# Kernel tuning notes

Measured on AMD Instinct MI355X. Metric: run time of the kernel, lower is better.

## Reference

```python
"""Two consecutive layers of an interleaved hybrid trunk for a diffusion / flow-matching
generator over latent tokens, with the context as an un-noised prefix of the same trunk.
Layer i uses token mixer (i mod 2): 0 = bidirectional S5 diagonal state-space layer,
1 = multi-scale 2-D pooling mixer. Each mixer branch is Mamba-style widened: one combined
input projection gives the branch input u and a SiLU gate path z (both D_INNER wide); the
gated branch output goes through one output projection into an adaLN-gated residual add.

Inputs:  x (BATCH, SEQ, D_MODEL), c (BATCH, D_MODEL), ctx (BATCH, CTX_LEN, D_MODEL),
         c_ctx (D_MODEL,), parameters stacked over layers / over layers of one mixer type.
Output:  (BATCH, SEQ, D_MODEL) latent stream after the final RMSNorm.
"""
import math
import jax, jax.numpy as jnp
from jax import lax


D_MODEL = 4096
BATCH = 2
SEQ = 8192
DEPTH = 2

CTX_LEN = 256
GRID_W = 64
N_MIXERS = 2
EXPAND = 2
D_INNER = EXPAND * D_MODEL
S5_GROUP = 16
S5_STATE = 64
S5_GROUPS = D_INNER // S5_GROUP
S5_CHUNK = 128
DT_MIN = 1e-3
DT_MAX = 1e-1
POOL_WINDOWS = (2, 4, 8, 16)
POOL_GROUPS = len(POOL_WINDOWS)
POOL_DIM = D_INNER // POOL_GROUPS
N_S5 = (DEPTH + 1) // 2
N_POOL = DEPTH // 2
RMS_EPS = 1e-6


def rmsnorm(x, w):
    xf = x.astype(jnp.float32)
    y = xf * lax.rsqrt(jnp.mean(xf * xf, axis=-1, keepdims=True) + RMS_EPS)
    return (y * w.astype(jnp.float32)).astype(x.dtype)


def adaln(cond, w, b):
    m = jax.nn.silu(cond) @ w + b
    return jnp.split(m, 3, axis=-1)


def s5_discretize(lam_re, lam_im, log_step, b_re, b_im, c_re, c_im):
    f32 = lambda a: a.astype(jnp.float32)
    lam = lax.complex(f32(lam_re), f32(lam_im))
    dt = jnp.exp(f32(log_step))[:, None]
    lam_bar = jnp.exp(lam * dt)
    b = lax.complex(f32(b_re), f32(b_im))
    b_bar = ((lam_bar - 1.0) / lam)[..., None] * b
    cm = lax.complex(f32(c_re), f32(c_im))
    return lam_bar, b_bar, cm


def _linear_recurrence(e1, e2):
    a1, b1 = e1
    a2, b2 = e2
    return a1 * a2, a2 * b1 + b2


def s5_scan(u, h0, lam_bar, b_bar, cm, reverse):
    bsz, length, _ = u.shape
    chunk = min(S5_CHUNK, length)
    n_chunks = length // chunk
    uf = u.astype(jnp.float32)
    if reverse:
        uf = uf[:, ::-1]
    ub = uf.reshape(bsz, n_chunks, chunk, S5_GROUPS, S5_GROUP).transpose(1, 0, 2, 3, 4)

    def step(h, u_blk):
        bu = jnp.einsum('gpj,btgj->btgp', b_bar, u_blk.astype(jnp.complex64))
        bu = bu.at[:, 0].add(lam_bar * h)
        a = jnp.broadcast_to(lam_bar, bu.shape)
        _, s = lax.associative_scan(_linear_recurrence, (a, bu), axis=1)
        y = jnp.einsum('gjp,btgp->btgj', cm, s).real
        return s[:, -1], y

    h_final, ys = lax.scan(step, h0, ub)
    y = ys.transpose(1, 0, 2, 3, 4).reshape(bsz, length, D_INNER)
    if reverse:
        y = y[:, ::-1]
    return y, h_final


def s5_bidirectional(u, uc, lam_re, lam_im, log_step, b_re, b_im, c_re, c_im):
    y_lat = 0.0
    y_ctx = 0.0
    for d, rev in enumerate((False, True)):
        lam_bar, b_bar, cm = s5_discretize(lam_re[d], lam_im[d], log_step[d],
                                           b_re[d], b_im[d], c_re[d], c_im[d])
        h0 = jnp.zeros((u.shape[0], S5_GROUPS, S5_STATE), jnp.complex64)
        yc, hc = s5_scan(uc, h0, lam_bar, b_bar, cm, rev)
        yl, _ = s5_scan(u, hc, lam_bar, b_bar, cm, rev)
        y_lat = y_lat + yl
        y_ctx = y_ctx + yc
    return y_lat, y_ctx


def s5_readout(y_scan, u, d_skip, w_glu, b_glu):
    y = y_scan + d_skip.astype(jnp.float32) * u.astype(jnp.float32)
    y = jax.nn.gelu(y).astype(u.dtype)
    return y * jax.nn.sigmoid(y @ w_glu + b_glu)


def window_bounds(n, w):
    pos = jnp.arange(n)
    return jnp.clip(pos - w // 2, 0, n), jnp.clip(pos + w - w // 2, 0, n)


def pool_group_deltas(u, on_grid):
    uf = u.astype(jnp.float32)
    bsz, length, _ = uf.shape
    deltas = []
    if on_grid:
        rows = length // GRID_W
        g = uf.reshape(bsz, rows, GRID_W, D_INNER)
        sat = jnp.pad(jnp.cumsum(jnp.cumsum(g, axis=1), axis=2), ((0, 0), (1, 0), (1, 0), (0, 0)))
        for k, w in enumerate(POOL_WINDOWS):
            s = sat[..., k * POOL_DIM:(k + 1) * POOL_DIM]
            r_lo, r_hi = window_bounds(rows, w)
            c_lo, c_hi = window_bounds(GRID_W, w)
            corner = lambda ri, ci: s[:, ri][:, :, ci]
            total = corner(r_hi, c_hi) - corner(r_lo, c_hi) - corner(r_hi, c_lo) + corner(r_lo, c_lo)
            count = ((r_hi - r_lo)[:, None] * (c_hi - c_lo)[None, :]).astype(jnp.float32)
            mean = (total / count[None, :, :, None]).reshape(bsz, length, POOL_DIM)
            deltas.append(mean - uf[..., k * POOL_DIM:(k + 1) * POOL_DIM])
    else:
        p = jnp.pad(jnp.cumsum(uf, axis=1), ((0, 0), (1, 0), (0, 0)))
        for k, w in enumerate(POOL_WINDOWS):
            sl = slice(k * POOL_DIM, (k + 1) * POOL_DIM)
            lo, hi = window_bounds(length, w)
            mean = (p[:, hi, sl] - p[:, lo, sl]) / (hi - lo).astype(jnp.float32)[None, :, None]
            deltas.append(mean - uf[..., sl])
    return deltas


def pool_mixer(u, on_grid, w_groups, scale):
    deltas = pool_group_deltas(u, on_grid)
    y = jnp.concatenate([d.astype(u.dtype) @ w_groups[k] for k, d in enumerate(deltas)], axis=-1)
    return y * scale


def setup_inputs(seed: int = 0) -> dict:
    key = jax.random.key(seed)
    ks = jax.random.split(key, 24)
    nrm = jax.random.normal
    G, P, J, E, D = S5_GROUPS, S5_STATE, S5_GROUP, D_INNER, D_MODEL
    lam_im_init = jnp.pi * jnp.arange(P, dtype=jnp.float32)
    return {
        'x': nrm(ks[0], (BATCH, SEQ, D), jnp.float32),
        'c': nrm(ks[1], (BATCH, D), jnp.float32),
        'ctx': nrm(ks[2], (BATCH, CTX_LEN, D), jnp.float32),
        'c_ctx': nrm(ks[3], (D,), jnp.float32),
        'norm_w': 1.0 + 0.01 * nrm(ks[4], (DEPTH, D), jnp.float32),
        'w_ada': nrm(ks[5], (DEPTH, D, 3 * D), jnp.float32) * D ** -0.5,
        'b_ada': 0.01 * nrm(ks[6], (DEPTH, 3 * D), jnp.float32),
        'w_in': nrm(ks[7], (DEPTH, D, 2 * E), jnp.float32) * D ** -0.5,
        'w_out': nrm(ks[8], (DEPTH, E, D), jnp.float32) * E ** -0.5,
        's5_lam_re': -0.5 + 0.01 * nrm(ks[9], (N_S5, 2, G, P), jnp.float32),
        's5_lam_im': lam_im_init + 0.01 * nrm(ks[10], (N_S5, 2, G, P), jnp.float32),
        's5_log_step': jax.random.uniform(ks[11], (N_S5, 2, G), jnp.float32,
                                          minval=math.log(DT_MIN), maxval=math.log(DT_MAX)),
        's5_b_re': nrm(ks[12], (N_S5, 2, G, P, J), jnp.float32) * (2 * J) ** -0.5,
        's5_b_im': nrm(ks[13], (N_S5, 2, G, P, J), jnp.float32) * (2 * J) ** -0.5,
        's5_c_re': nrm(ks[14], (N_S5, 2, G, J, P), jnp.float32) * P ** -0.5,
        's5_c_im': nrm(ks[15], (N_S5, 2, G, J, P), jnp.float32) * P ** -0.5,
        's5_d': nrm(ks[16], (N_S5, E), jnp.float32),
        's5_w_glu': nrm(ks[17], (N_S5, E, E), jnp.float32) * E ** -0.5,
        's5_b_glu': 0.01 * nrm(ks[18], (N_S5, E), jnp.float32),
        'pool_w': nrm(ks[19], (N_POOL, POOL_GROUPS, POOL_DIM, POOL_DIM), jnp.float32) * POOL_DIM ** -0.5,
        'pool_scale': 1.0 + 0.02 * nrm(ks[20], (N_POOL, E), jnp.float32),
        'final_norm_w': 1.0 + 0.01 * nrm(ks[21], (D,), jnp.float32),
    }


def reference(x, c, ctx, c_ctx, norm_w, w_ada, b_ada, w_in, w_out,
              s5_lam_re, s5_lam_im, s5_log_step, s5_b_re, s5_b_im, s5_c_re, s5_c_im,
              s5_d, s5_w_glu, s5_b_glu, pool_w, pool_scale, final_norm_w):
    for i in range(DEPTH):
        kind = i % N_MIXERS
        j = i // N_MIXERS
        ctx_later = any(l % N_MIXERS == 0 for l in range(i + 1, DEPTH))
        shift, scale, gate = adaln(c, w_ada[i], b_ada[i])
        h = rmsnorm(x, norm_w[i]) * (1.0 + scale[:, None]) + shift[:, None]
        u, z = jnp.split(h @ w_in[i], 2, axis=-1)
        if kind == 0 or ctx_later:
            shift_c, scale_c, gate_c = adaln(c_ctx, w_ada[i], b_ada[i])
            hc = rmsnorm(ctx, norm_w[i]) * (1.0 + scale_c) + shift_c
            uc, zc = jnp.split(hc @ w_in[i], 2, axis=-1)
        if kind == 0:
            y_lat_scan, y_ctx_scan = s5_bidirectional(
                u, uc, s5_lam_re[j], s5_lam_im[j], s5_log_step[j],
                s5_b_re[j], s5_b_im[j], s5_c_re[j], s5_c_im[j])
            y_lat = s5_readout(y_lat_scan, u, s5_d[j], s5_w_glu[j], s5_b_glu[j])
            if ctx_later:
                y_ctx = s5_readout(y_ctx_scan, uc, s5_d[j], s5_w_glu[j], s5_b_glu[j])
        else:
            y_lat = pool_mixer(u, True, pool_w[j], pool_scale[j])
            if ctx_later:
                y_ctx = pool_mixer(uc, False, pool_w[j], pool_scale[j])
        x = x + gate[:, None] * ((y_lat * jax.nn.silu(z)) @ w_out[i])
        if ctx_later:
            ctx = ctx + gate_c * ((y_ctx * jax.nn.silu(zc)) @ w_out[i])
    return rmsnorm(x, final_norm_w)
```

## Files before the change

### kernel.hip

```cpp
#include <hip/hip_runtime.h>
#include <cstdio>
#include <cstdint>

#ifndef MK_N_LAUNCHES
#define MK_N_LAUNCHES 1
#endif
constexpr int N_PHASES = 12;

constexpr int DM = 4096, NB = 2, SEQ = 8192, CTXL = 256, EI = 8192, NG = 512, NP = 64, NJ = 16;
constexpr int M = NB * SEQ;
constexpr int MC = NB * CTXL;
constexpr int MT = M + MC;
constexpr float RMS_EPS = 1e-6f;
constexpr int NWAVES = 8;
constexpr int NGEMM_P2 = 216;

constexpr size_t MiB = 1u << 20;
constexpr size_t WS_CTL = 0, CTL_ZERO_BYTES = 64 * 1024;
constexpr size_t WS_MODP = 1 * MiB;
constexpr size_t WS_S5B = 2 * MiB;
constexpr size_t WS_S5C = 10 * MiB;
constexpr size_t WS_S5K = 18 * MiB;
constexpr size_t WS_S5L = 20 * MiB;
constexpr size_t WS_WIN0 = 24 * MiB, WS_WIN1 = 152 * MiB, WS_WGLU = 280 * MiB, WS_WOUT0 = 408 * MiB, WS_WOUT1 = 472 * MiB, WS_WPOOL = 536 * MiB;
// ... 76 lines not shown
        return;
    }
    const int nwg = nM * nN; int wgid = L;
    { const int q = nwg / NXCD, r = nwg % NXCD, xcd = wgid % NXCD, off = wgid / NXCD; wgid = (xcd < r ? xcd * (q + 1) : r * (q + 1) + (xcd - r) * q) + off; }
    const int nig = WGM * nN, gid = wgid / nig, fm = gid * WGM, gsz = (nM - fm) < WGM ? (nM - fm) : WGM;
    pm = fm + ((wgid % nig) % gsz); pn = (wgid % nig) / gsz;
}
struct StaticOrder {
    int nM, nN, G, c;
    __device__ __forceinline__ bool next(int i, Unit& u) const { const int L = i * G + c; if (L >= nM * nN) return false; static_unit(L, nM, nN, u.pm, u.pn); u.grp = 0; return true; }
};
struct CtxOrder {
    int G, c;
    __device__ __forceinline__ bool next(int i, Unit& u) const { const int L = i * G + c; if (L >= 256) return false; const int cu = L >> 2; u.grp = L & 3; u.pm = 64 + (cu >> 5); u.pn = cu & 31; return true; }
};
struct PoolOrder {
    int G, c;
    __device__ __forceinline__ bool next(int i, Unit& u) const { const int L = i * G + c; if (L >= 2048) return false; u.grp = L >> 9; static_unit(L & 511, 64, 8, u.pm, u.pn); return true; }
};

template <bool Q8>
struct EpiInProj {
    static constexpr bool PERM = true, I8 = Q8;
    bf16* U; bf16* SZ; int gm; const float* rowscale; const float* qr;
    __device__ __forceinline__ void operator()(const f32x4 (&acc)[2][2][4][2], const Unit& u, int wr, int wc, int fr, int fq) const {
        const int row0 = u.pm * BM + wr * 64 + fr; const bool isz = u.pn >= 32;
        bf16* base = isz ? SZ : U; const int col0 = (isz ? u.pn - 32 : u.pn) * BM + wc * 32 + 8 * fq;
        const bool g_ = gm && !isz;
#pragma unroll
        for (int ai = 0; ai < 2; ++ai)
#pragma unroll
            for (int m = 0; m < 4; ++m) { const int row = row0 + ai * HALF + m * 16;
                bf16* rowp = g_ ? base + ((size_t)((row >> 13) * NG + (col0 >> 4)) * SEQ + (row & (SEQ - 1))) * 16 + (col0 & 15) : base + (size_t)row * EI + col0;
                const int bjs = g_ ? 8 * SEQ * 16 : HALF;
                float dq = 1.0f; if (Q8) dq = rowscale[(size_t)row * 32] * (qr[0] * (1.0f / ::Q8));
#pragma unroll
                for (int bj = 0; bj < 2; ++bj) { f32x4 v0 = acc[ai][bj][m][0], v1 = acc[ai][bj][m][1];
                    if (Q8) { const i32x4 q0 = __builtin_bit_cast(i32x4, v0), q1 = __builtin_bit_cast(i32x4, v1);
                        v0 = (f32x4){(float)q0[0], (float)q0[1], (float)q0[2], (float)q0[3]} * dq; v1 = (f32x4){(float)q1[0], (float)q1[1], (float)q1[2], (float)q1[3]} * dq; }
                    if (isz) {
#pragma unroll
                        for (int j = 0; j < 4; ++j) { v0[j] = silu_f(v0[j]); v1[j] = silu_f(v1[j]); } }
                    u32x4 w; w.x = cvt_pk_bf16(v0[0], v0[1]); w.y = cvt_pk_bf16(v0[2], v0[3]); w.z = cvt_pk_bf16(v1[0], v1[1]); w.w = cvt_pk_bf16(v1[2], v1[3]);
                    if (isz) __builtin_nontemporal_store(w, (u32x4*)(rowp + (size_t)bj * bjs)); else *(u32x4*)(rowp + (size_t)bj * bjs) = w; }
                asm volatile("" ::: "memory"); }
    }
};
template <bool Q8>
struct EpiCtx {
    static constexpr bool PERM = false, I8 = Q8;
    float* P; const float* rowscale; const float* qr;
    __device__ __forceinline__ void operator()(const f32x4 (&acc)[2][2][4][2], const Unit& u, int wr, int wc, int fr, int fq) const {
        const int row0 = (u.pm - 64) * BM + wr * 64 + fr, col0 = u.pn * BM + wc * 32 + 4 * fq; float* base = P + (size_t)u.grp * MC * EI;
#pragma unroll
        for (int ai = 0; ai < 2; ++ai)
#pragma unroll
            for (int m = 0; m < 4; ++m) { const int row = row0 + ai * HALF + m * 16; float* rowp = base + (size_t)row * EI + col0;
                float dq = 1.0f; if (Q8) dq = rowscale[(size_t)(M + row) * 32] * (qr[0] * (1.0f / ::Q8));
#pragma unroll
                for (int bj = 0; bj < 2; ++bj)
#pragma unroll
                    for (int n = 0; n < 2; ++n) { f32x4 v = acc[ai][bj][m][n];
                        if (Q8) { const i32x4 q = __builtin_bit_cast(i32x4, v); v = (f32x4){(float)q[0], (float)q[1], (float)q[2], (float)q[3]} * dq; }
                        *(f32x4*)(rowp + bj * HALF + n * 16) = v; } }
    }
};
struct EpiGlu {
    static constexpr bool PERM = true, I8 = true;
    const bf16* YA; const bf16* SZ; bf16* V; const float* bias; const float* qr;
    __device__ __forceinline__ void operator()(const f32x4 (&acc)[2][2][4][2], const Unit& u, int wr, int wc, int fr, int fq) const {
        const int row0 = u.pm * BM + wr * 64 + fr, col0 = u.pn * BM + wc * 32 + 8 * fq;
        const float GATE_DEQ = YA8_R * qr[1] * (1.0f / (::Q8 * ::Q8));
        f32x4 bv[2][2];
#pragma unroll
        for (int bj = 0; bj < 2; ++bj)
#pragma unroll
            for (int n = 0; n < 2; ++n) bv[bj][n] = *(const f32x4*)(bias + col0 + bj * HALF + 4 * n);
#pragma unroll
        for (int ai = 0; ai < 2; ++ai)
#pragma unroll
            for (int m = 0; m < 4; ++m) { const int row = row0 + ai * HALF + m * 16; const size_t off = (size_t)row * EI + col0;
                const size_t offy = ((size_t)((row >> 13) * NG + (col0 >> 4)) * SEQ + (row & (SEQ - 1))) * 16 + (col0 & 15);
#pragma unroll
                for (int bj = 0; bj < 2; ++bj) { const u32x4 yv = __builtin_nontemporal_load((const u32x4*)(YA + offy + (size_t)bj * 8 * SEQ * 16)), zv = __builtin_nontemporal_load((const u32x4*)(SZ + off + bj * HALF));
                    const i32x4 q0 = __builtin_bit_cast(i32x4, acc[ai][bj][m][0]), q1 = __builtin_bit_cast(i32x4, acc[ai][bj][m][1]);
                    const f32x4 g0 = (f32x4){(float)q0[0], (float)q0[1], (float)q0[2], (float)q0[3]} * GATE_DEQ + bv[bj][0], g1 = (f32x4){(float)q1[0], (float)q1[1], (float)q1[2], (float)q1[3]} * GATE_DEQ + bv[bj][1];
                    float o[8];
                    o[0] = bf_lo(yv.x) * bf_lo(zv.x) * fast_sigmoid(g0[0]); o[1] = bf_hi(yv.x) * bf_hi(zv.x) * fast_sigmoid(g0[1]);
                    o[2] = bf_lo(yv.y) * bf_lo(zv.y) * fast_sigmoid(g0[2]); o[3] = bf_hi(yv.y) * bf_hi(zv.y) * fast_sigmoid(g0[3]);
                    o[4] = bf_lo(yv.z) * bf_lo(zv.z) * fast_sigmoid(g1[0]); o[5] = bf_hi(yv.z) * bf_hi(zv.z) * fast_sigmoid(g1[1]);
                    o[6] = bf_lo(yv.w) * bf_lo(zv.w) * fast_sigmoid(g1[2]); o[7] = bf_hi(yv.w) * bf_hi(zv.w) * fast_sigmoid(g1[3]);
                    u32x4 w; w.x = cvt_pk_bf16(o[0], o[1]); w.y = cvt_pk_bf16(o[2], o[3]); w.z = cvt_pk_bf16(o[4], o[5]); w.w = cvt_pk_bf16(o[6], o[7]);
                    *(u32x4*)(V + off + bj * HALF) = w; } }
    }
};
struct EpiPool {
    static constexpr bool PERM = true, I8 = false;
    const bf16* SZ; bf16* V; const float* scale;
    __device__ __forceinline__ void operator()(const f32x4 (&acc)[2][2][4][2], const Unit& u, int wr, int wc, int fr, int fq) const {
        const int row0 = u.pm * BM + wr * 64 + fr, col0 = u.grp * 2048 + u.pn * BM + wc * 32 + 8 * fq;
        f32x4 sv[2][2];
#pragma unroll
        for (int bj = 0; bj < 2; ++bj)
#pragma unroll
            for (int n = 0; n < 2; ++n) sv[bj][n] = *(const f32x4*)(scale + col0 + bj * HALF + 4 * n);
#pragma unroll
        for (int ai = 0; ai < 2; ++ai)
#pragma unroll
            for (int m = 0; m < 4; ++m) { const size_t off = (size_t)(row0 + ai * HALF + m * 16) * EI + col0;
#pragma unroll
                for (int bj = 0; bj < 2; ++bj) { const u32x4 zv = __builtin_nontemporal_load((const u32x4*)(SZ + off + bj * HALF));
                    const f32x4 g0 = acc[ai][bj][m][0] * sv[bj][0], g1 = acc[ai][bj][m][1] * sv[bj][1];
                    u32x4 w; w.x = cvt_pk_bf16(g0[0] * bf_lo(zv.x), g0[1] * bf_hi(zv.x)); w.y = cvt_pk_bf16(g0[2] * bf_lo(zv.y), g0[3] * bf_hi(zv.y));
                    w.z = cvt_pk_bf16(g1[0] * bf_lo(zv.z), g1[1] * bf_hi(zv.z)); w.w = cvt_pk_bf16(g1[2] * bf_lo(zv.w), g1[3] * bf_hi(zv.w));
                    *(u32x4*)(V + off + bj * HALF) = w; } }
    }
};
template <bool BASE_BF16>
struct EpiOut {
    static constexpr bool PERM = true, I8 = false;
    const void* base; bf16* out; const float* gp0; const float* gp1; const float* gb;
    __device__ __forceinline__ void operator()(const f32x4 (&acc)[2][2][4][2], const Unit& u, int wr, int wc, int fr, int fq) const {
        const int row0 = u.pm * BM + wr * 64 + fr, col0 = u.pn * BM + wc * 32 + 8 * fq; const int b = u.pm >> 5;
        f32x4 gv[2][2];
#pragma unroll
        for (int bj = 0; bj < 2; ++bj)
#pragma unroll
            for (int n = 0; n < 2; ++n) { const int c = col0 + bj * HALF + 4 * n;
                gv[bj][n] = *(const f32x4*)(gp0 + b * 12288 + 8192 + c) + *(const f32x4*)(gp1 + b * 12288 + 8192 + c) + *(const f32x4*)(gb + c); }
#pragma unroll
        for (int ai = 0; ai < 2; ++ai)
#pragma unroll
            for (int m = 0; m < 4; ++m) { const size_t off = (size_t)(row0 + ai * HALF + m * 16) * DM + col0;
#pragma unroll
                for (int bj = 0; bj < 2; ++bj) {
                    f32x4 b0, b1;
                    if (BASE_BF16) { const u32x4 bw = *(const u32x4*)((const bf16*)base + off + bj * HALF); b0 = (f32x4){bf_lo(bw.x), bf_hi(bw.x), bf_lo(bw.y), bf_hi(bw.y)}; b1 = (f32x4){bf_lo(bw.z), bf_hi(bw.z), bf_lo(bw.w), bf_hi(bw.w)}; }
                    else { b0 = __builtin_nontemporal_load((const f32x4*)((const float*)base + off + bj * HALF)); b1 = __builtin_nontemporal_load((const f32x4*)((const float*)base + off + bj * HALF + 4)); }
                    const f32x4 o0 = b0 + gv[bj][0] * acc[ai][bj][m][0], o1 = b1 + gv[bj][1] * acc[ai][bj][m][1];
                    u32x4 w; w.x = cvt_pk_bf16(o0[0], o0[1]); w.y = cvt_pk_bf16(o0[2], o0[3]); w.z = cvt_pk_bf16(o1[0], o1[1]); w.w = cvt_pk_bf16(o1[2], o1[3]);
                    *(u32x4*)(out + off + bj * HALF) = w; }
                if (m & 1) asm volatile("" ::: "memory"); }
    }
};

template <class Epi, class Sched>
__device__ __forceinline__ void gemm_phase(PG8_LAS unsigned char* lds, const Gemm g, const Sched& S, const Epi& E, int wave_) {
    const int wid = wave_, lane = lane_id_asm(), tid = wid * 64 + lane, wr = wid >> 2, wc = wid & 3, fr = lane & 15, fq = lane >> 4;
    const int K = g.K, nt = K / BK;
    unsigned voffA[2], voffB[2];
#pragma unroll
    for (int i = 0; i < 2; ++i) { int R, C; stage_rc(tid * 16 + i * 8192, R, C); const int Rb = Epi::PERM ? ((R & ~31) + perm32(R & 31)) : R;
        voffA[i] = g.a_gm == 2 ? (unsigned)(((C >> 3) * SEQ + R) * 16) : g.a_gm ? (unsigned)(((C >> 4) * SEQ + R) * 32 + (C & 15) * 2) : (unsigned)(R * g.lda + C) * 2u; voffB[i] = (unsigned)(Rb * g.ldb + C) * 2u; }
    const int gmb = g.a_gm == 2 ? 16 : 32;
    const size_t kstep = (size_t)(BK * 2), kstepA = g.a_gm ? (size_t)(128 / gmb) * SEQ * gmb : kstep;
    const size_t hsA = g.a_gm ? (size_t)HALF * gmb : (size_t)HALF * g.lda * 2, hsB = (size_t)HALF * g.ldb * 2;
#define PG8_PANEL_A(u_) (g.a_gm ? (const char*)g.A + ((size_t)((u_).pm >> 5) * NG * SEQ + (size_t)((u_).pm & 31) * BM) * gmb : (const char*)(g.A + (size_t)(u_).grp * g.a_gs) + (size_t)(u_).pm * 2 * hsA)
    const unsigned ldsw = (unsigned)wid * 1024u;
    const int aoff = lds_byte(wr * 64 + fr, fq * 8), boff = lds_byte(wc * 32 + fr, fq * 8);
#define PG8_SA(b, h) (((b) * 2 + (h)) * HTB)
#define PG8_SB(b, h) ((4 + (b) * 2 + (h)) * HTB)
#define PG8_STAGE(bufoff, gbase, voff) do { _Pragma("unroll") for (int _i = 0; _i < 2; ++_i) \
        __builtin_amdgcn_global_load_lds((const unsigned*)((const char*)(gbase) + (voff)[_i]), (PG8_LAS unsigned*)(lds + (bufoff) + ldsw + _i * 8192), 16, 0, 0); } while (0)
#define PG8_LD2(off_) __builtin_shufflevector(*(const PG8_LAS i32x4*)(lds + (off_)), *(const PG8_LAS i32x4*)(lds + (off_) + 1024), 0, 1, 2, 3, 4, 5, 6, 7)
#define PG8_LDA(dst, b, h) do { _Pragma("unroll") for (int m = 0; m < 4; ++m) dst[m] = PG8_LD2(PG8_SA(b, h) + aoff + m * 2048); } while (0)
#define PG8_LDB(dst, b, h) do { _Pragma("unroll") for (int n = 0; n < 2; ++n) dst[n] = PG8_LD2(PG8_SB(b, h) + boff + n * 2048); } while (0)
#define PG8_HALF(x_, k_) __builtin_bit_cast(bf16x8, __builtin_shufflevector((x_), (x_), 4 * (k_), 4 * (k_) + 1, 4 * (k_) + 2, 4 * (k_) + 3))
#define PG8_HALFI(x_, k_) __builtin_shufflevector((x_), (x_), 4 * (k_), 4 * (k_) + 1, 4 * (k_) + 2, 4 * (k_) + 3)
#define PG8_MMA(ai, bj, At, Bt) do { __builtin_amdgcn_s_setprio(1); \
        if constexpr (Epi::I8) { _Pragma("unroll") for (int m = 0; m < 4; ++m) _Pragma("unroll") for (int n = 0; n < 2; ++n) { \
            i32x4 c_ = __builtin_bit_cast(i32x4, acc[ai][bj][m][n]); \
            c_ = __builtin_amdgcn_mfma_i32_16x16x64_i8(PG8_HALFI(Bt[n], 0), PG8_HALFI(At[m], 0), c_, 0, 0, 0); \
            c_ = __builtin_amdgcn_mfma_i32_16x16x64_i8(PG8_HALFI(Bt[n], 1), PG8_HALFI(At[m], 1), c_, 0, 0, 0); \
            acc[ai][bj][m][n] = __builtin_bit_cast(f32x4, c_); } } \
        else { _Pragma("unroll") for (int m = 0; m < 4; ++m) _Pragma("unroll") for (int n = 0; n < 2; ++n) { \
            acc[ai][bj][m][n] = __builtin_amdgcn_mfma_f32_16x16x32_bf16(PG8_HALF(Bt[n], 0), PG8_HALF(At[m], 0), acc[ai][bj][m][n], 0, 0, 0); \
            acc[ai][bj][m][n] = __builtin_amdgcn_mfma_f32_16x16x32_bf16(PG8_HALF(Bt[n], 1), PG8_HALF(At[m], 1), acc[ai][bj][m][n], 0, 0, 0); } } \
        __builtin_amdgcn_s_setprio(0); } while (0)
#define PG8_WAIT_V(n) asm volatile("s_waitcnt vmcnt(" #n ")" ::: "memory")
#define PG8_WAIT_L(n) asm volatile("s_waitcnt lgkmcnt(" #n ")" ::: "memory")
#define PG8_BAR __builtin_amdgcn_s_barrier()
#define PG8_SCHED __builtin_amdgcn_sched_barrier(0)
    Unit cur, nxt; int ui = 0;
    if (!S.next(0, cur)) return;
    f32x4 acc[2][2][4][2];
#pragma unroll
    for (int a = 0; a < 2; ++a)
#pragma unroll
        for (int b = 0; b < 2; ++b)
#pragma unroll
            for (int m = 0; m < 4; ++m)
#pragma unroll
                for (int n = 0; n < 2; ++n) acc[a][b][m][n] = (f32x4){0.f, 0.f, 0.f, 0.f};
    i32x8 At[4], B0[2], B1[2];
    const char* cA = PG8_PANEL_A(cur); const char* cB = (const char*)(g.Bt + (size_t)cur.grp * g.b_gs) + (size_t)cur.pn * 2 * hsB;
    PG8_STAGE(PG8_SB(0, 0), cB, voffB); PG8_STAGE(PG8_SB(0, 1), cB + hsB, voffB); PG8_STAGE(PG8_SA(0, 0), cA, voffA); PG8_STAGE(PG8_SA(0, 1), cA + hsA, voffA);
    if (wr == 1) PG8_BAR;
    PG8_WAIT_V(2); PG8_BAR;
    PG8_STAGE(PG8_SB(1, 0), cB + kstep, voffB); PG8_STAGE(PG8_SA(1, 0), cA + kstepA, voffA); PG8_STAGE(PG8_SB(1, 1), cB + hsB + kstep, voffB); PG8_STAGE(PG8_SA(1, 1), cA + kstepA + hsA, voffA);
    PG8_WAIT_V(0); PG8_BAR;
    for (;;) {
        const bool has_next = S.next(ui + 1, nxt);
        const char* nA = has_next ? PG8_PANEL_A(nxt) : cA; const char* nB = has_next ? (const char*)(g.Bt + (size_t)nxt.grp * g.b_gs) + (size_t)nxt.pn * 2 * hsB : cB;
#define PG8_WAIT_V0 do { if (t == 0) PG8_WAIT_V(24); else PG8_WAIT_V(8); } while (0)
#pragma clang loop unroll(disable)
        for (int t = 0; t < nt; t += 2) {
            const bool last = (t == nt - 2);
            const char* a1 = cA + (size_t)(t + 1) * kstepA;
            const char* a2 = last ? nA : cA + (size_t)(t + 2) * kstepA; const char* b2 = last ? nB : cB + (size_t)(t + 2) * kstep;
            const char* a3 = a2 + kstepA; const char* b3 = b2 + kstep;
            PG8_LDB(B0, 0, 0); PG8_LDB(B1, 0, 1); PG8_SCHED; PG8_LDA(At, 0, 0); if (t != 0) PG8_STAGE(PG8_SA(1, 1), a1 + hsA, voffA);
            PG8_WAIT_V0; PG8_WAIT_L(0); PG8_BAR; PG8_MMA(0, 0, At, B0); PG8_MMA(0, 1, At, B1); PG8_BAR; PG8_SCHED;
            PG8_LDA(At, 0, 1); PG8_STAGE(PG8_SB(0, 0), b2, voffB); PG8_STAGE(PG8_SB(0, 1), b2 + hsB, voffB); PG8_STAGE(PG8_SA(0, 0), a2, voffA);
            PG8_WAIT_V0; PG8_WAIT_L(0); PG8_BAR; PG8_MMA(1, 0, At, B0); PG8_MMA(1, 1, At, B1); PG8_BAR; PG8_SCHED;
            PG8_LDB(B0, 1, 0); PG8_LDB(B1, 1, 1); PG8_SCHED; PG8_LDA(At, 1, 0); PG8_STAGE(PG8_SA(0, 1), a2 + hsA, voffA);
            PG8_WAIT_V0; PG8_WAIT_L(0); PG8_BAR; PG8_MMA(0, 0, At, B0); PG8_MMA(0, 1, At, B1); PG8_BAR; PG8_SCHED;
            PG8_LDA(At, 1, 1); PG8_STAGE(PG8_SB(1, 0), b3, voffB); PG8_STAGE(PG8_SB(1, 1), b3 + hsB, voffB); PG8_STAGE(PG8_SA(1, 0), a3, voffA);
            PG8_WAIT_V(8); PG8_WAIT_L(0); PG8_BAR; PG8_MMA(1, 0, At, B0); PG8_MMA(1, 1, At, B1); PG8_BAR; PG8_SCHED;
        }
        PG8_STAGE(PG8_SA(1, 1), nA + kstepA + hsA, voffA);
        if (wr == 0) PG8_BAR;
// ... 62 lines not shown
    }
    nloc = mine > 0u ? mine : 1u; nx = cnt > 0u ? cnt : 1u;
}
__device__ __forceinline__ void xcd_barrier(const XcdBarrier& b) {
    asm volatile("s_waitcnt vmcnt(0)" ::: "memory");
    __syncthreads();
    if (threadIdx.x == 0) {
        unsigned* bar = b.bar;
        __builtin_amdgcn_s_waitcnt(0);
        unsigned nloc = b.st[0], nx = b.st[1];
        if (nloc == 0u) { xcd_barrier_complete(bar, b.x, nloc, nx); b.st[0] = nloc; b.st[1] = nx; }
        const unsigned old = xb_add(&bar[XB_XSUB(b.x)], 1u);
        const unsigned gen = old / nloc;
        if (old + 1u == (gen + 1u) * nloc) {
            __builtin_amdgcn_fence(__ATOMIC_RELEASE, "agent");
            asm volatile("s_waitcnt vmcnt(0)" ::: "memory");
            const unsigned og = xb_add(&bar[XB_TOP], 1u);
            const unsigned tg = og / nx;
            if (og + 1u == (tg + 1u) * nx) xb_add(&bar[XB_TOPGEN], 1u);
            else XB_SPIN(xb_ld(&bar[XB_TOPGEN]) == tg, bar);
            __builtin_amdgcn_fence(__ATOMIC_ACQUIRE, "agent");
            xb_add(&bar[XB_XGEN(b.x)], 1u);
            asm volatile("s_waitcnt vmcnt(0)" ::: "memory");
        } else {
            XB_SPIN(xb_ld(&bar[XB_XGEN(b.x)]) == gen, bar);
            __builtin_amdgcn_fence(__ATOMIC_ACQUIRE, "agent");
            asm volatile("s_waitcnt vmcnt(0)" ::: "memory");
        }
    }
    __syncthreads();
}

struct Args {
    const float *x, *c, *ctx, *c_ctx, *norm_w, *w_ada, *b_ada, *w_in, *w_out;
    const float *lam_re, *lam_im, *log_step, *b_re, *b_im, *c_re, *c_im, *s5_d, *w_glu, *b_glu, *pool_w, *pool_scale, *final_norm_w;
    float* out; unsigned char* ws; int ph_lo, ph_hi;
};
struct Ctx {
    LAS unsigned char* lds; int tid, lane, wave, G, wg;
};

__device__ __forceinline__ void p0_transpose_item(const float* W, int K, int N, bf16* WT, LAS float* scr, int item, int lane) {
    const int nblk = N / 32, kb = item / nblk, nb = item % nblk, k0 = 64 * kb, n0 = 32 * nb;
    float ld[32];
#pragma unroll
    for (int i = 0; i < 32; ++i) ld[i] = __builtin_nontemporal_load(W + (size_t)(k0 + 2 * i + (lane >> 5)) * N + n0 + (lane & 31));
#pragma unroll
    for (int i = 0; i < 32; ++i) scr[(2 * i + (lane >> 5)) * 33 + (lane & 31)] = ld[i];
    asm volatile("s_waitcnt lgkmcnt(0)" ::: "memory");
    const int c = lane & 7;
#pragma unroll
    for (int j = 0; j < 4; ++j) { const int n = (lane >> 3) + 8 * j; const LAS float* s = scr + (8 * c) * 33 + n;
        u32x4 o; o.x = cvt_pk_bf16(s[0 * 33], s[1 * 33]); o.y = cvt_pk_bf16(s[2 * 33], s[3 * 33]); o.z = cvt_pk_bf16(s[4 * 33], s[5 * 33]); o.w = cvt_pk_bf16(s[6 * 33], s[7 * 33]);
        __builtin_nontemporal_store(o, (GAS u32x4*)(WT + (size_t)(n0 + n) * K + k0 + 8 * c)); }
    asm volatile("s_waitcnt lgkmcnt(0)" ::: "memory");
}

__device__ __forceinline__ void p0_transpose_item_i8(const float* W, int K, int N, unsigned char* WT, LAS float* scr, int item, int lane, float inv_r) {
    const int nblk = N / 32, pi = item >> 1, kb = 2 * (pi / nblk) + (item & 1), nb = pi % nblk, k0 = 64 * kb, n0 = 32 * nb;
    float ld[32];
#pragma unroll
    for (int i = 0; i < 32; ++i) ld[i] = __builtin_nontemporal_load(W + (size_t)(k0 + 2 * i + (lane >> 5)) * N + n0 + (lane & 31));
#pragma unroll
    for (int i = 0; i < 32; ++i) scr[(2 * i + (lane >> 5)) * 33 + (lane & 31)] = ld[i];
    asm volatile("s_waitcnt lgkmcnt(0)" ::: "memory");
    const int n = lane & 31, hf = lane >> 5; const LAS float* sp = scr + (32 * hf) * 33 + n;
    unsigned w[8];
#pragma unroll
    for (int q = 0; q < 8; ++q) w[q] = pack_i8x4(sp[(4 * q + 0) * 33], sp[(4 * q + 1) * 33], sp[(4 * q + 2) * 33], sp[(4 * q + 3) * 33], inv_r);
    GAS u32x4* dst = (GAS u32x4*)(WT + (size_t)(n0 + n) * K + k0 + 32 * hf);
    dst[0] = (u32x4){w[0], w[1], w[2], w[3]}; dst[1] = (u32x4){w[4], w[5], w[6], w[7]};
    asm volatile("s_waitcnt lgkmcnt(0)" ::: "memory");
}

template <int SET>
__device__ __forceinline__ void p0_convert(const Args& a, const Ctx& F, int gw, int NGW, float r_in, float r_glu) {
    unsigned char* ws = a.ws;
    LAS float* scr = (LAS float*)(F.lds + F.wave * 16384);
    constexpr int I_IN = (DM / 64) * (2 * EI / 32), I_GLU = (EI / 64) * (EI / 32), I_OUT = (EI / 64) * (DM / 32), I_POOL = (2048 / 64) * (2048 / 32);
    if (SET == 0) {
        for (int r = gw; r < I_IN; r += NGW) { if (Q8_L0) p0_transpose_item_i8(a.w_in, DM, 2 * EI, ws + WS_WIN0, scr, r, F.lane, 1.0f / r_in); else p0_transpose_item(a.w_in, DM, 2 * EI, (bf16*)(ws + WS_WIN0), scr, r, F.lane); }
    } else {
        constexpr int NITEMS = I_GLU + 2 * I_OUT + I_IN + 4 * I_POOL;
        for (int it = gw; it < NITEMS; it += NGW) {
            int r = it;
            if (r < I_GLU) { p0_transpose_item_i8(a.w_glu, EI, EI, ws + WS_WGLU, scr, r, F.lane, 1.0f / r_glu); continue; } r -= I_GLU;
            if (r < I_OUT) { p0_transpose_item(a.w_out, EI, DM, (bf16*)(ws + WS_WOUT0), scr, r, F.lane); continue; } r -= I_OUT;
            if (r < I_IN) { if (Q8_L1) p0_transpose_item_i8(a.w_in + (size_t)DM * 2 * EI, DM, 2 * EI, ws + WS_WIN1, scr, r, F.lane, 1.0f / r_in); else p0_transpose_item(a.w_in + (size_t)DM * 2 * EI, DM, 2 * EI, (bf16*)(ws + WS_WIN1), scr, r, F.lane); continue; } r -= I_IN;
            if (r < 4 * I_POOL) { const int k = r / I_POOL; p0_transpose_item(a.pool_w + (size_t)k * 2048 * 2048, 2048, 2048, (bf16*)(ws + WS_WPOOL) + (size_t)k * 2048 * 2048, scr, r % I_POOL, F.lane); continue; } r -= 4 * I_POOL;
            p0_transpose_item(a.w_out + (size_t)EI * DM, EI, DM, (bf16*)(ws + WS_WOUT1), scr, r, F.lane);
        }
    }
}
__device__ __forceinline__ void p0_prologue(const Args& a, const Ctx& F) {
    unsigned char* ws = a.ws;
    {
        LAS float* sc = (LAS float*)F.lds;
        LAS float* red = (LAS float*)(F.lds + 49152);
        for (int i = F.tid; i < 3 * DM; i += NWAVES * 64) { const int r = i / DM, k = i % DM; const float v = (r < 2) ? a.c[r * DM + k] : a.c_ctx[k]; sc[i] = silu_f(v); }
        __syncthreads();
        float* modp = (float*)(ws + WS_MODP);
        for (int u = F.wg; u < 768; u += F.G) {
            const int layer = u / 384, r = u % 384, kh = r / 192, cb = r % 192;
            const int kbeg = kh * 2048 + F.wave * 256;
            const float* W = a.w_ada + (size_t)layer * DM * 12288 + (size_t)kbeg * 12288 + cb * 64 + F.lane;
            float a0 = 0.f, a1 = 0.f, a2 = 0.f;
#pragma unroll 16
            for (int k = 0; k < 256; ++k) { const float w = __builtin_nontemporal_load(W + (size_t)k * 12288); a0 += sc[kbeg + k] * w; a1 += sc[DM + kbeg + k] * w; a2 += sc[2 * DM + kbeg + k] * w; }
            red[(F.wave * 3 + 0) * 64 + F.lane] = a0; red[(F.wave * 3 + 1) * 64 + F.lane] = a1; red[(F.wave * 3 + 2) * 64 + F.lane] = a2;
            __syncthreads();
            if (F.tid < 192) { const int rr = F.tid / 64, cc = F.tid % 64; float s = 0.f;
#pragma unroll
                for (int w = 0; w < 8; ++w) s += red[(w * 3 + rr) * 64 + cc];
                modp[((size_t)(layer * 2 + kh) * 3 + rr) * 12288 + cb * 64 + cc] = s; }
            __syncthreads();
        }
    }
    const int gw = F.wg * NWAVES + F.wave, NGW = F.G * NWAVES;
    float r_in, r_glu;
    {
        LAS float* rq = (LAS float*)(F.lds + 56000);
        float s0 = 0.f, s1 = 0.f;
#pragma unroll 4
        for (int i = 0; i < 32; ++i) { const float x0 = a.w_in[F.tid + 512 * i], x1 = a.w_glu[F.tid + 512 * i]; s0 += x0 * x0; s1 += x1 * x1; }
        s0 = wave_sum(s0); s1 = wave_sum(s1);
        if (F.lane == 0) { rq[F.wave] = s0; rq[8 + F.wave] = s1; }
        __syncthreads();
        float t0 = 0.f, t1 = 0.f;
#pragma unroll
        for (int w = 0; w < 8; ++w) { t0 += rq[w]; t1 += rq[8 + w]; }
        r_in = WIN8_KSIG * sqrtf(t0 * (1.0f / 16384.0f)); r_glu = WG8_KSIG * sqrtf(t1 * (1.0f / 16384.0f));
        if (F.wg == 0 && F.tid == 0) { ((float*)(ws + WS_QR))[0] = r_in; ((float*)(ws + WS_QR))[1] = r_glu; }
    }
    __syncthreads();
    for (int it = F.wave * F.G + F.wg; it < 2 * NG; it += NGW) {
        LAS f32x2* bbs = (LAS f32x2*)(F.lds + F.wave * 16384); LAS f32x2* lms = bbs + 64 * 16;
        {
            const int p = F.lane;
            const float lre = a.lam_re[it * NP + p], lim = a.lam_im[it * NP + p], dt = __expf(a.log_step[it]);
            const float ar = lre * dt, th = lim * dt;
            const float em1 = expm1f(ar), er = em1 + 1.0f; float sn, cs; sincosf(th, &sn, &cs);
            const float sh = sinf(0.5f * th);
            const float lbr = er * cs, lbi = er * sn;
            const float nr = em1 * cs - 2.0f * sh * sh, ni = lbi;
            const float d2 = lre * lre + lim * lim;
            const float c0r = (nr * lre + ni * lim) / d2, c0i = (ni * lre - nr * lim) / d2;
            ((float2*)(ws + WS_S5L))[it * NP + p] = make_float2(lbr * lbr - lbi * lbi, 2.0f * lbr * lbi);
            lms[p] = (f32x2){lbr, lbi};
            const float* bre = a.b_re + ((size_t)it * NP + p) * NJ; const float* bim = a.b_im + ((size_t)it * NP + p) * NJ;
            float br[16], bi[16], lr_[16], li_[16];
#pragma unroll
            for (int j = 0; j < 16; ++j) { const float x = bre[j], y = bim[j]; br[j] = c0r * x - c0i * y; bi[j] = c0r * y + c0i * x; bbs[p * 16 + j] = (f32x2){br[j], bi[j]};
                lr_[j] = lbr * br[j] - lbi * bi[j]; li_[j] = lbr * bi[j] + lbi * br[j]; }
            bf16* Bf = (bf16*)(ws + WS_S5B) + (size_t)it * 2 * 4 * 64 * 8;
#pragma unroll
            for (int sx = 0; sx < 2; ++sx)
#pragma unroll
                for (int h = 0; h < 2; ++h) {
                    u32x4 wr_, wi_;
                    if (sx == 0) { wr_.x = cvt_pk_bf16(lr_[8 * h + 0], lr_[8 * h + 1]); wr_.y = cvt_pk_bf16(lr_[8 * h + 2], lr_[8 * h + 3]); wr_.z = cvt_pk_bf16(lr_[8 * h + 4], lr_[8 * h + 5]); wr_.w = cvt_pk_bf16(lr_[8 * h + 6], lr_[8 * h + 7]);
                                   wi_.x = cvt_pk_bf16(li_[8 * h + 0], li_[8 * h + 1]); wi_.y = cvt_pk_bf16(li_[8 * h + 2], li_[8 * h + 3]); wi_.z = cvt_pk_bf16(li_[8 * h + 4], li_[8 * h + 5]); wi_.w = cvt_pk_bf16(li_[8 * h + 6], li_[8 * h + 7]); }
                    else         { wr_.x = cvt_pk_bf16(br[8 * h + 0], br[8 * h + 1]); wr_.y = cvt_pk_bf16(br[8 * h + 2], br[8 * h + 3]); wr_.z = cvt_pk_bf16(br[8 * h + 4], br[8 * h + 5]); wr_.w = cvt_pk_bf16(br[8 * h + 6], br[8 * h + 7]);
                                   wi_.x = cvt_pk_bf16(bi[8 * h + 0], bi[8 * h + 1]); wi_.y = cvt_pk_bf16(bi[8 * h + 2], bi[8 * h + 3]); wi_.z = cvt_pk_bf16(bi[8 * h + 4], bi[8 * h + 5]); wi_.w = cvt_pk_bf16(bi[8 * h + 6], bi[8 * h + 7]); }
                    const int blk = 2 * (p >> 5), ln = (p & 31) + 32 * sx;
                    *(u32x4*)(Bf + ((size_t)(h * 4 + blk + 0) * 64 + ln) * 8) = wr_;
                    *(u32x4*)(Bf + ((size_t)(h * 4 + blk + 1) * 64 + ln) * 8) = wi_;
                }
        }
        asm volatile("s_waitcnt lgkmcnt(0)" ::: "memory");
        {
            const int j = F.lane & 15, kq = F.lane >> 4;
            const float* cre = a.c_re + ((size_t)it * NJ + j) * NP; const float* cim = a.c_im + ((size_t)it * NJ + j) * NP;
            bf16* Cf = (bf16*)(ws + WS_S5C) + (size_t)it * 2 * 4 * 64 * 8;
#pragma unroll
// ... 442 lines not shown
```

Before: 7.412 ms.

## Software-pipeline weight conversion loads and drop nontemporal loads in GEMM epilogues

```diff
diff --git a/kernel.hip b/kernel.hip
--- a/kernel.hip
+++ b/kernel.hip
@@ -182,7 +182,7 @@
             for (int m = 0; m < 4; ++m) { const int row = row0 + ai * HALF + m * 16; const size_t off = (size_t)row * EI + col0;
                 const size_t offy = ((size_t)((row >> 13) * NG + (col0 >> 4)) * SEQ + (row & (SEQ - 1))) * 16 + (col0 & 15);
 #pragma unroll
-                for (int bj = 0; bj < 2; ++bj) { const u32x4 yv = __builtin_nontemporal_load((const u32x4*)(YA + offy + (size_t)bj * 8 * SEQ * 16)), zv = __builtin_nontemporal_load((const u32x4*)(SZ + off + bj * HALF));
+                for (int bj = 0; bj < 2; ++bj) { const u32x4 yv = *(const u32x4*)(YA + offy + (size_t)bj * 8 * SEQ * 16), zv = *(const u32x4*)(SZ + off + bj * HALF);
                     const i32x4 q0 = __builtin_bit_cast(i32x4, acc[ai][bj][m][0]), q1 = __builtin_bit_cast(i32x4, acc[ai][bj][m][1]);
                     const f32x4 g0 = (f32x4){(float)q0[0], (float)q0[1], (float)q0[2], (float)q0[3]} * GATE_DEQ + bv[bj][0], g1 = (f32x4){(float)q1[0], (float)q1[1], (float)q1[2], (float)q1[3]} * GATE_DEQ + bv[bj][1];
                     float o[8];
@@ -209,7 +209,7 @@
 #pragma unroll
             for (int m = 0; m < 4; ++m) { const size_t off = (size_t)(row0 + ai * HALF + m * 16) * EI + col0;
 #pragma unroll
-                for (int bj = 0; bj < 2; ++bj) { const u32x4 zv = __builtin_nontemporal_load((const u32x4*)(SZ + off + bj * HALF));
+                for (int bj = 0; bj < 2; ++bj) { const u32x4 zv = *(const u32x4*)(SZ + off + bj * HALF);
                     const f32x4 g0 = acc[ai][bj][m][0] * sv[bj][0], g1 = acc[ai][bj][m][1] * sv[bj][1];
                     u32x4 w; w.x = cvt_pk_bf16(g0[0] * bf_lo(zv.x), g0[1] * bf_hi(zv.x)); w.y = cvt_pk_bf16(g0[2] * bf_lo(zv.y), g0[3] * bf_hi(zv.y));
                     w.z = cvt_pk_bf16(g1[0] * bf_lo(zv.z), g1[1] * bf_hi(zv.z)); w.w = cvt_pk_bf16(g1[2] * bf_lo(zv.w), g1[3] * bf_hi(zv.w));
@@ -236,7 +236,7 @@
                 for (int bj = 0; bj < 2; ++bj) {
                     f32x4 b0, b1;
                     if (BASE_BF16) { const u32x4 bw = *(const u32x4*)((const bf16*)base + off + bj * HALF); b0 = (f32x4){bf_lo(bw.x), bf_hi(bw.x), bf_lo(bw.y), bf_hi(bw.y)}; b1 = (f32x4){bf_lo(bw.z), bf_hi(bw.z), bf_lo(bw.w), bf_hi(bw.w)}; }
-                    else { b0 = __builtin_nontemporal_load((const f32x4*)((const float*)base + off + bj * HALF)); b1 = __builtin_nontemporal_load((const f32x4*)((const float*)base + off + bj * HALF + 4)); }
+                    else { b0 = *(const f32x4*)((const float*)base + off + bj * HALF); b1 = *(const f32x4*)((const float*)base + off + bj * HALF + 4); }
                     const f32x4 o0 = b0 + gv[bj][0] * acc[ai][bj][m][0], o1 = b1 + gv[bj][1] * acc[ai][bj][m][1];
                     u32x4 w; w.x = cvt_pk_bf16(o0[0], o0[1]); w.y = cvt_pk_bf16(o0[2], o0[3]); w.z = cvt_pk_bf16(o1[0], o1[1]); w.w = cvt_pk_bf16(o1[2], o1[3]);
                     *(u32x4*)(out + off + bj * HALF) = w; }
@@ -465,14 +465,44 @@
         for (int r = gw; r < I_IN; r += NGW) { if (Q8_L0) p0_transpose_item_i8(a.w_in, DM, 2 * EI, ws + WS_WIN0, scr, r, F.lane, 1.0f / r_in); else p0_transpose_item(a.w_in, DM, 2 * EI, (bf16*)(ws + WS_WIN0), scr, r, F.lane); }
     } else {
         constexpr int NITEMS = I_GLU + 2 * I_OUT + I_IN + 4 * I_POOL;
-        for (int it = gw; it < NITEMS; it += NGW) {
-            int r = it;
-            if (r < I_GLU) { p0_transpose_item_i8(a.w_glu, EI, EI, ws + WS_WGLU, scr, r, F.lane, 1.0f / r_glu); continue; } r -= I_GLU;
-            if (r < I_OUT) { p0_transpose_item(a.w_out, EI, DM, (bf16*)(ws + WS_WOUT0), scr, r, F.lane); continue; } r -= I_OUT;
-            if (r < I_IN) { if (Q8_L1) p0_transpose_item_i8(a.w_in + (size_t)DM * 2 * EI, DM, 2 * EI, ws + WS_WIN1, scr, r, F.lane, 1.0f / r_in); else p0_transpose_item(a.w_in + (size_t)DM * 2 * EI, DM, 2 * EI, (bf16*)(ws + WS_WIN1), scr, r, F.lane); continue; } r -= I_IN;
-            if (r < 4 * I_POOL) { const int k = r / I_POOL; p0_transpose_item(a.pool_w + (size_t)k * 2048 * 2048, 2048, 2048, (bf16*)(ws + WS_WPOOL) + (size_t)k * 2048 * 2048, scr, r % I_POOL, F.lane); continue; } r -= 4 * I_POOL;
-            p0_transpose_item(a.w_out + (size_t)EI * DM, EI, DM, (bf16*)(ws + WS_WOUT1), scr, r, F.lane);
-        }
+        struct Desc { const float* src; unsigned char* dst; int K, N, k0, n0, i8; };
+        auto decode = [&](int it) __attribute__((always_inline)) { Desc d; int r = it;
+            if (r < I_GLU) { d.src = a.w_glu; d.dst = ws + WS_WGLU; d.K = EI; d.N = EI; d.i8 = 1; }
+            else if ((r -= I_GLU) < I_OUT) { d.src = a.w_out; d.dst = ws + WS_WOUT0; d.K = EI; d.N = DM; d.i8 = 0; }
+            else if ((r -= I_OUT) < I_IN) { d.src = a.w_in + (size_t)DM * 2 * EI; d.dst = ws + WS_WIN1; d.K = DM; d.N = 2 * EI; d.i8 = 0; }
+            else if ((r -= I_IN) < 4 * I_POOL) { const int k = r / I_POOL; r -= k * I_POOL; d.src = a.pool_w + (size_t)k * 2048 * 2048; d.dst = ws + WS_WPOOL + (size_t)k * 2048 * 2048 * 2; d.K = 2048; d.N = 2048; d.i8 = 0; }
+            else { r -= 4 * I_POOL; d.src = a.w_out + (size_t)EI * DM; d.dst = ws + WS_WOUT1; d.K = EI; d.N = DM; d.i8 = 0; }
+            const int nblk = d.N / 32;
+            if (d.i8) { const int pi = r >> 1; d.k0 = 64 * (2 * (pi / nblk) + (r & 1)); d.n0 = 32 * (pi % nblk); } else { d.k0 = 64 * (r / nblk); d.n0 = 32 * (r % nblk); }
+            return d; };
+        static_assert(Q8_L1 == 0, "the converter path assumes a bf16 layer-1 in-projection weight");
+        const int lane = F.lane, lr = lane >> 3, lc = 4 * (lane & 7);
+        const float inv_rg = 1.0f / r_glu;
+#define CV_LOAD(B, itx) do { const int itc_ = (itx) < NITEMS ? (itx) : NITEMS - 1; const Desc q_ = decode(itc_); const float* p_ = q_.src + (size_t)(q_.k0 + lr) * q_.N + q_.n0 + lc; \
+        _Pragma("unroll") for (int i = 0; i < 8; ++i) B[i] = __builtin_nontemporal_load((const f32x4*)(p_ + (size_t)(8 * i) * q_.N)); } while (0)
+#define CV_FIN(B, itx) do { if ((itx) < NITEMS) { const Desc d = decode(itx); \
+        _Pragma("unroll") for (int i = 0; i < 8; ++i) { LAS float* w_ = scr + (8 * i + lr) * 33 + lc; w_[0] = B[i][0]; w_[1] = B[i][1]; w_[2] = B[i][2]; w_[3] = B[i][3]; } \
+        asm volatile("s_waitcnt lgkmcnt(0)" ::: "memory"); \
+        if (d.i8) { const int n = lane & 31, hf = lane >> 5; const LAS float* sp = scr + (32 * hf) * 33 + n; unsigned w[8]; \
+            _Pragma("unroll") for (int q = 0; q < 8; ++q) w[q] = pack_i8x4(sp[(4 * q + 0) * 33], sp[(4 * q + 1) * 33], sp[(4 * q + 2) * 33], sp[(4 * q + 3) * 33], inv_rg); \
+            GAS u32x4* dst = (GAS u32x4*)(d.dst + (size_t)(d.n0 + n) * d.K + d.k0 + 32 * hf); \
+            dst[0] = (u32x4){w[0], w[1], w[2], w[3]}; dst[1] = (u32x4){w[4], w[5], w[6], w[7]}; \
+        } else { const int c = lane & 7; \
+            _Pragma("unroll") for (int j = 0; j < 4; ++j) { const int n = (lane >> 3) + 8 * j; const LAS float* sq = scr + (8 * c) * 33 + n; \
+                u32x4 o; o.x = cvt_pk_bf16(sq[0 * 33], sq[1 * 33]); o.y = cvt_pk_bf16(sq[2 * 33], sq[3 * 33]); o.z = cvt_pk_bf16(sq[4 * 33], sq[5 * 33]); o.w = cvt_pk_bf16(sq[6 * 33], sq[7 * 33]); \
+                __builtin_nontemporal_store(o, (GAS u32x4*)((bf16*)d.dst + (size_t)(d.n0 + n) * d.K + d.k0 + 8 * c)); } } \
+        asm volatile("s_waitcnt lgkmcnt(0)" ::: "memory"); } } while (0)
+        f32x4 b0[8], b1[8], b2[8];
+        int it = gw;
+        CV_LOAD(b0, it); CV_LOAD(b1, it + NGW);
+        while (it < NITEMS) {
+            CV_LOAD(b2, it + 2 * NGW); CV_FIN(b0, it);
+            CV_LOAD(b0, it + 3 * NGW); CV_FIN(b1, it + NGW);
+            CV_LOAD(b1, it + 4 * NGW); CV_FIN(b2, it + 2 * NGW);
+            it += 3 * NGW;
+        }
+#undef CV_LOAD
+#undef CV_FIN
     }
 }
 __device__ __forceinline__ void p0_prologue(const Args& a, const Ctx& F) {
```

Result: no change. 7.361 ms, median of 2 (-0.7%).
